# Kernel tuning notes

Hardware: AMD Instinct MI355X
Metric: run time of the kernel (lower is better)

## Reference

```python
import math
import jax, jax.numpy as jnp
from jax import lax


D_MODEL = 2048
BATCH = 1
SEQ = 8192
DEPTH = 1
DEC_BATCH = 8
DEC_SEQ = 2048

D_MIX = D_MODEL
D_RWKV = D_MIX // 2
D_DIFF = D_MIX - D_RWKV
RWKV_HEAD = 64
N_RWKV_HEADS = D_RWKV // RWKV_HEAD
DIFF_VDIM = 128
N_DIFF_HEADS = D_DIFF // DIFF_VDIM
DIFF_QK = DIFF_VDIM // 2
LORA_W = 64
LORA_A = 64
ROPE_DIMS = DIFF_QK // 4
ROPE_THETA = 500000.0
Q_BLOCK = 128
RMS_EPS = 1e-6
GN_EPS = 64e-5
DECAY_SCALE = 0.606531

SHIFT_COLS = 3 * D_RWKV + LORA_W + LORA_A
D_IN = SHIFT_COLS + D_RWKV + 4 * D_DIFF


def rms_norm(x, g, eps=RMS_EPS):
    xf = x.astype(jnp.float32)
    y = xf * lax.rsqrt(jnp.mean(xf * xf, axis=-1, keepdims=True) + eps)
    return y * g.astype(jnp.float32)


def centred_shift(z, mu):
    prev = jnp.pad(z[:, :-1], ((0, 0), (1, 0), (0, 0)))
    nxt = jnp.pad(z[:, 1:], ((0, 0), (0, 1), (0, 0)))
    return z + mu * (0.5 * (prev + nxt) - z)


def rope_partial(x):
    T = x.shape[1]
    half = ROPE_DIMS // 2
    inv = ROPE_THETA ** (-jnp.arange(half, dtype=jnp.float32) * 2.0 / ROPE_DIMS)
    ang = jnp.arange(T, dtype=jnp.float32)[:, None] * inv[None, :]
    cos = jnp.cos(ang)[None, :, None, None, :]
    sin = jnp.sin(ang)[None, :, None, None, :]
    x1 = x[..., :half]
    x2 = x[..., half:ROPE_DIMS]
    return jnp.concatenate([x1 * cos - x2 * sin, x2 * cos + x1 * sin, x[..., ROPE_DIMS:]], axis=-1)


def rwkv7_scan(r, w, k, v, kk, b, reverse):
    B, T, H, N = r.shape
    seq = tuple(jnp.moveaxis(t, 1, 0) for t in (r, w, k, v, kk, b))

    def step(S, inp):
        r_t, w_t, k_t, v_t, kk_t, b_t = inp
        sa = jnp.einsum('bhvk,bhk->bhv', S, -kk_t)
        S = S * w_t[:, :, None, :] + sa[..., None] * b_t[:, :, None, :] + v_t[..., None] * k_t[:, :, None, :]
        return S, jnp.einsum('bhvk,bhk->bhv', S, r_t)

    S0 = jnp.zeros((B, H, N, N), jnp.float32)
    _, o = lax.scan(step, S0, seq, reverse=reverse)
    return jnp.moveaxis(o, 0, 1)


def rwkv7_mixer(zs, g, w0, w_up, a0, a_up, k_k, k_a, r_k, gn_gain, gn_bias):
    B, T, _ = zs.shape
    H, N = N_RWKV_HEADS, RWKV_HEAD
    hs = lambda t: t.reshape(B, T, H, N)
    r = zs[..., :D_RWKV]
    k = zs[..., D_RWKV:2 * D_RWKV]
    v = zs[..., 2 * D_RWKV:3 * D_RWKV]
    wd = zs[..., 3 * D_RWKV:3 * D_RWKV + LORA_W]
    ad = zs[..., 3 * D_RWKV + LORA_W:]
    kk = hs(k * k_k)
    kk = kk * lax.rsqrt(jnp.maximum(jnp.sum(kk * kk, axis=-1, keepdims=True), 1e-12))
    o = jnp.zeros((B, T, H, N), jnp.float32)
    for d, rev in enumerate((False, True)):
        w = jnp.exp(-DECAY_SCALE * jax.nn.sigmoid(w0[d] + jnp.tanh(wd) @ w_up[d]))
        a = jax.nn.sigmoid(a0[d] + ad @ a_up[d])
        k_d = k * (1.0 + (a - 1.0) * k_a)
        o = o + rwkv7_scan(hs(r), hs(w), hs(k_d), hs(v), kk, hs(a) * kk, rev)
    mean = jnp.mean(o, axis=-1, keepdims=True)
    var = jnp.mean(jnp.square(o - mean), axis=-1, keepdims=True)
    on = ((o - mean) * lax.rsqrt(var + GN_EPS)).reshape(B, T, D_RWKV) * gn_gain + gn_bias
    bonus = jnp.sum(hs(r) * hs(k) * r_k, axis=-1, keepdims=True) * hs(v)
    return (on + bonus.reshape(B, T, D_RWKV)) * jax.nn.silu(g)


def diff_attn_mixer(q, k, v, g, q_gain, k_gain, lambda_qk, subln_gain, lambda_init):
    B, T, _ = q.shape
    H = N_DIFF_HEADS
    qh = rope_partial(rms_norm(q.reshape(B, T, H, 2, DIFF_QK), q_gain))
    kh = rope_partial(rms_norm(k.reshape(B, T, H, 2, DIFF_QK), k_gain))
    vh = v.reshape(B, T, H, DIFF_VDIM)
    scale = DIFF_QK ** -0.5
    lam = (jnp.exp(jnp.sum(lambda_qk[0] * lambda_qk[1])) - jnp.exp(jnp.sum(lambda_qk[2] * lambda_qk[3]))
           + lambda_init)
    nb = T // Q_BLOCK
    qb = jnp.swapaxes(qh.reshape(B, nb, Q_BLOCK, H, 2, DIFF_QK), 0, 1)

    def block(qi):
        s = jnp.einsum('bqhcd,bkhcd->bhcqk', qi, kh) * scale
        p = jax.nn.softmax(s, axis=-1)
        attn = p[:, :, 0] - lam * p[:, :, 1]
        return jnp.einsum('bhqk,bkhd->bqhd', attn, vh)

    o = jnp.swapaxes(lax.map(block, qb), 0, 1).reshape(B, T, H, DIFF_VDIM)
    o = rms_norm(o, subln_gain) * (1.0 - lambda_init)
    return o.reshape(B, T, D_DIFF) * jax.nn.silu(g)


def encoder_layer(x, lambda_init, norm_gain, w_in, mu_shift, w0, w_up, a0, a_up, k_k, k_a, r_k,
                  gn_gain, gn_bias, q_norm_gain, k_norm_gain, lambda_qk, subln_gain, w_out):
    f32 = jnp.float32
    h = rms_norm(x, norm_gain)
    proj = h @ w_in.astype(f32)
    zs = centred_shift(proj[..., :SHIFT_COLS], mu_shift.astype(f32))
    g_r = proj[..., SHIFT_COLS:SHIFT_COLS + D_RWKV]
    off = SHIFT_COLS + D_RWKV
    q_d = proj[..., off:off + D_DIFF]
    k_d = proj[..., off + D_DIFF:off + 2 * D_DIFF]
    v_d = proj[..., off + 2 * D_DIFF:off + 3 * D_DIFF]
    g_d = proj[..., off + 3 * D_DIFF:off + 4 * D_DIFF]
    y_r = rwkv7_mixer(zs, g_r, w0.astype(f32), w_up.astype(f32), a0.astype(f32), a_up.astype(f32),
                      k_k.astype(f32), k_a.astype(f32), r_k.astype(f32), gn_gain.astype(f32), gn_bias.astype(f32))
    y_d = diff_attn_mixer(q_d, k_d, v_d, g_d, q_norm_gain, k_norm_gain, lambda_qk.astype(f32),
                          subln_gain, lambda_init)
    out = jnp.concatenate([y_r, y_d], axis=-1) @ w_out.astype(f32)
    return (x.astype(f32) + out).astype(x.dtype)


def setup_inputs(seed: int = 0) -> dict:
    key = jax.random.key(seed)
    ks = jax.random.split(key, 20)
    nrm = lambda k, shape, s: s * jax.random.normal(k, shape, jnp.float32)
    return {
        'x_prompt': nrm(ks[0], (BATCH, SEQ, D_MODEL), 1.0),
        'x_sample': nrm(ks[1], (DEC_BATCH, DEC_SEQ, D_MODEL), 1.0),
        'norm_gain': 1.0 + nrm(ks[2], (DEPTH, D_MODEL), 0.02),
        'w_in': nrm(ks[3], (DEPTH, D_MODEL, D_IN), D_MODEL ** -0.5),
        'mu_shift': 0.5 + nrm(ks[4], (DEPTH, SHIFT_COLS), 0.1),
        'w0': nrm(ks[5], (DEPTH, 2, D_RWKV), 1.0),
        'w_up': nrm(ks[6], (DEPTH, 2, LORA_W, D_RWKV), 0.1 * LORA_W ** -0.5),
        'a0': nrm(ks[7], (DEPTH, 2, D_RWKV), 0.5),
        'a_up': nrm(ks[8], (DEPTH, 2, LORA_A, D_RWKV), 0.1 * LORA_A ** -0.5),
        'k_k': 0.85 + nrm(ks[9], (DEPTH, D_RWKV), 0.05),
        'k_a': 1.0 + nrm(ks[10], (DEPTH, D_RWKV), 0.05),
        'r_k': nrm(ks[11], (DEPTH, N_RWKV_HEADS, RWKV_HEAD), 0.1),
        'gn_gain': 1.0 + nrm(ks[12], (DEPTH, D_RWKV), 0.02),
        'gn_bias': nrm(ks[13], (DEPTH, D_RWKV), 0.02),
        'q_norm_gain': 1.0 + nrm(ks[14], (DEPTH, DIFF_QK), 0.02),
        'k_norm_gain': 1.0 + nrm(ks[15], (DEPTH, DIFF_QK), 0.02),
        'lambda_qk': nrm(ks[16], (DEPTH, 4, DIFF_QK), 0.1),
        'subln_gain': 1.0 + nrm(ks[17], (DEPTH, DIFF_VDIM), 0.02),
        'w_out': nrm(ks[18], (DEPTH, D_MIX, D_MODEL), D_MIX ** -0.5),
    }


def reference(x_prompt, x_sample, norm_gain, w_in, mu_shift, w0, w_up, a0, a_up, k_k, k_a, r_k,
              gn_gain, gn_bias, q_norm_gain, k_norm_gain, lambda_qk, subln_gain, w_out):
    y_prompt = x_prompt
    y_sample = x_sample
    for l in range(DEPTH):
        lambda_init = 0.8 - 0.6 * math.exp(-0.3 * l)
        params = (norm_gain[l], w_in[l], mu_shift[l], w0[l], w_up[l], a0[l], a_up[l], k_k[l], k_a[l],
                  r_k[l], gn_gain[l], gn_bias[l], q_norm_gain[l], k_norm_gain[l], lambda_qk[l],
                  subln_gain[l], w_out[l])
        y_prompt = encoder_layer(y_prompt, lambda_init, *params)
        y_sample = encoder_layer(y_sample, lambda_init, *params)
    return (y_prompt, y_sample)
```

## Files before the change

kernel.hip:

```cpp
#include <hip/hip_runtime.h>
#include <hip/hip_cooperative_groups.h>
#include <cstdio>
#include <cstdint>
namespace cg = cooperative_groups;
#define MK_N_LAUNCHES 1
namespace pg8 {
#define PG8_LAS __attribute__((address_space(3)))
typedef unsigned short bf16_t;
typedef short bf16x8 __attribute__((ext_vector_type(8)));
typedef float f32x4 __attribute__((ext_vector_type(4)));
typedef unsigned u32x4 __attribute__((ext_vector_type(4)));
constexpr int BM = 256, BK = 64, HALF = 128, HTB = HALF * BK * 2  , STAGE_BYTES = 8 * HTB, NXCD = 8, WGM = 8;

__host__ __device__ __forceinline__ int lds_byte(int r, int c) { const int st = (r >> 4) * 2 + (c >> 5), rr = r & 15, cc = c & 31, ob = rr * 64 + cc * 2; return st * 1024 + (ob ^ (((ob >> 9) & 1) << 5)); }
__host__ __device__ __forceinline__ void stage_rc(int b, int& R, int& C) { const int st = b / 1024, sb = b % 1024, swz = sb ^ (((sb >> 9) & 1) << 5); R = (st >> 1) * 16 + swz / 64; C = (st & 1) * 32 + (swz % 64) / 2; }
__host__ __device__ __forceinline__ int perm32(int rho) { const int n = rho >> 4, i = rho & 15; return 8 * (i >> 2) + 4 * n + (i & 3); }

struct Unit { int pm, pn; };
struct Gemm { const bf16_t* A; const bf16_t* Bt; int M, N, K; };

struct StaticOrder {
    int nM, nN, nwg, G, c;
    __host__ __device__ void init(int M, int N, int G_, int c_) { nM = M / BM; nN = N / BM; nwg = nM * nN; G = G_; c = c_; }
    __host__ __device__ bool next(int i, Unit& u) const {
        const long L = (long)i * G + c; if (L >= nwg) return false;
        int wgid = (int)L; { const int q = nwg / NXCD, r = nwg % NXCD, xcd = wgid % NXCD, off = wgid / NXCD; wgid = (xcd < r ? xcd * (q + 1) : r * (q + 1) + (xcd - r) * q) + off; }
        const int nig = WGM * nN, gid = wgid / nig, fm = gid * WGM, gsz = (nM - fm) < WGM ? (nM - fm) : WGM;
        u.pm = fm + ((wgid % nig) % gsz); u.pn = (wgid % nig) / gsz; return true;
    }
    __device__ __forceinline__ void a_ready(const Unit&) const {}
    __device__ __forceinline__ void done(const Unit&) const {}
};


typedef float f32x2 __attribute__((ext_vector_type(2)));
typedef __bf16 bf16x2_t __attribute__((ext_vector_type(2)));
__device__ __forceinline__ unsigned cvt_pk_bf16(float lo, float hi) { f32x2 v = {lo, hi}; bf16x2_t b = __builtin_convertvector(v, bf16x2_t); return __builtin_bit_cast(unsigned, b); }

struct EpiBf16 {
    static constexpr bool PERM = true, AFTER_DRAIN = false;
    bf16_t* O; int ldc; int nvalid;
    __device__ __forceinline__ void operator()(const f32x4 (&acc)[2][2][4][2], const Unit& u, int wr, int wc, int fr, int fq) const {
        const int row0 = u.pm * BM + wr * 64 + fr; const int col0 = u.pn * BM + wc * 32 + 8 * fq;
#pragma unroll
        for (int ai = 0; ai < 2; ++ai)
#pragma unroll
            for (int m = 0; m < 4; ++m) { bf16_t* rowp = O + (size_t)(row0 + ai * HALF + m * 16) * ldc + col0;
#pragma unroll
                for (int bj = 0; bj < 2; ++bj) { if (col0 + bj * HALF < nvalid) { const f32x4 v0 = acc[ai][bj][m][0], v1 = acc[ai][bj][m][1];
                    u32x4 w; w.x = cvt_pk_bf16(v0[0], v0[1]); w.y = cvt_pk_bf16(v0[2], v0[3]); w.z = cvt_pk_bf16(v1[0], v1[1]); w.w = cvt_pk_bf16(v1[2], v1[3]);
                    *(u32x4*)(rowp + bj * HALF) = w; } } }
    }
};
struct EpiResF32 {
    static constexpr bool PERM = false, AFTER_DRAIN = false;
    const float* xp; const float* xs; float* out;
    __device__ __forceinline__ void operator()(const f32x4 (&acc)[2][2][4][2], const Unit& u, int wr, int wc, int fr, int fq) const {
        const int row0 = u.pm * BM + wr * 64 + fr; const int col0 = u.pn * BM + wc * 32 + 4 * fq;
        const float* xb = (u.pm * BM < 8192) ? xp : (xs - (size_t)8192 * 2048);
#pragma unroll
        for (int ai = 0; ai < 2; ++ai)
#pragma unroll
            for (int m = 0; m < 4; ++m) { const size_t off = (size_t)(row0 + ai * HALF + m * 16) * 2048 + col0;
#pragma unroll
                for (int bj = 0; bj < 2; ++bj)
#pragma unroll
                    for (int n = 0; n < 2; ++n) { const f32x4 xv = *(const f32x4*)(xb + off + bj * HALF + n * 16); *(f32x4*)(out + off + bj * HALF + n * 16) = xv + acc[ai][bj][m][n]; } }
    }
};
template <class Epi, class Sched, bool ALIGN_EPI = false, bool SP2 = false>
__device__ __forceinline__ void gemm_phase(PG8_LAS unsigned char* lds, const Gemm g, const Sched& S, const Epi& E) {
    const int tid = threadIdx.x, wid = __builtin_amdgcn_readfirstlane(tid >> 6), lane = tid & 63, wr = wid >> 2, wc = wid & 3, fr = lane & 15, fq = lane >> 4;
    const int K = g.K, nt = K / BK;
    unsigned voffA[2], voffB[2];
#pragma unroll
    for (int i = 0; i < 2; ++i) { int R, C; stage_rc(tid * 16 + i * 8192, R, C); const int Rb = Epi::PERM ? ((R & ~31) + perm32(R & 31)) : R;
        voffA[i] = (unsigned)(R * K + C) * 2u; voffB[i] = (unsigned)(Rb * K + C) * 2u; }
    const size_t kstep = (size_t)(BK * 2);
    const size_t hstep = (size_t)HALF * K * 2;
    const size_t tstep = 2 * hstep;
    const unsigned ldsw = (unsigned)wid * 1024u;
    const int aoff = lds_byte(wr * 64 + fr, fq * 8), boff = lds_byte(wc * 32 + fr, fq * 8);
#define PG8_SA(b, h) (((b) * 2 + (h)) * HTB)
#define PG8_SB(b, h) ((4 + (b) * 2 + (h)) * HTB)
#define PG8_STAGE(bufoff, gbase, voff) do { _Pragma("unroll") for (int _i = 0; _i < 2; ++_i) \
        __builtin_amdgcn_global_load_lds((const unsigned*)((const char*)(gbase) + (voff)[_i]), (PG8_LAS unsigned*)(lds + (bufoff) + ldsw + _i * 8192), 16, 0, 0); } while (0)
#define PG8_LDA(dst, b, h) do { _Pragma("unroll") for (int m = 0; m < 4; ++m) _Pragma("unroll") for (int k = 0; k < 2; ++k) dst[m][k] = *(const PG8_LAS bf16x8*)(lds + PG8_SA(b, h) + aoff + m * 2048 + k * 1024); } while (0)
#define PG8_LDB(dst, b, h) do { _Pragma("unroll") for (int n = 0; n < 2; ++n) _Pragma("unroll") for (int k = 0; k < 2; ++k) dst[n][k] = *(const PG8_LAS bf16x8*)(lds + PG8_SB(b, h) + boff + n * 2048 + k * 1024); } while (0)
#define PG8_MMA(ai, bj, At, Bt) do { __builtin_amdgcn_s_setprio(1); _Pragma("unroll") for (int m = 0; m < 4; ++m) _Pragma("unroll") for (int n = 0; n < 2; ++n) _Pragma("unroll") for (int k = 0; k < 2; ++k) \
        acc[ai][bj][m][n] = __builtin_amdgcn_mfma_f32_16x16x32_bf16(Bt[n][k], At[m][k], acc[ai][bj][m][n], 0, 0, 0); __builtin_amdgcn_s_setprio(0); } while (0)
#define PG8_WAIT_V(n) asm volatile("s_waitcnt vmcnt(" #n ")" ::: "memory")
#define PG8_WAIT_L(n) asm volatile("s_waitcnt lgkmcnt(" #n ")" ::: "memory")
#define PG8_BAR __builtin_amdgcn_s_barrier()
#define PG8_SCHED __builtin_amdgcn_sched_barrier(0)
    Unit cur, nxt; int ui = 0;
    if (!S.next(0, cur)) return;
    f32x4 acc[2][2][4][2];
#pragma unroll
    for (int a = 0; a < 2; ++a)
#pragma unroll
        for (int b = 0; b < 2; ++b)
#pragma unroll
            for (int m = 0; m < 4; ++m)
#pragma unroll
                for (int n = 0; n < 2; ++n) acc[a][b][m][n] = (f32x4){0.f, 0.f, 0.f, 0.f};
    bf16x8 At[4][2], B0[2][2], B1[2][2];
    const char* cA = (const char*)g.A + (size_t)cur.pm * tstep; const char* cB = (const char*)g.Bt + (size_t)cur.pn * tstep;
    S.a_ready(cur);
    if constexpr (SP2) {
        PG8_STAGE(PG8_SB(0, 0), cB, voffB); PG8_STAGE(PG8_SB(0, 1), cB + hstep, voffB); PG8_STAGE(PG8_SA(0, 0), cA, voffA); PG8_STAGE(PG8_SA(0, 1), cA + hstep, voffA);
        if (wr == 1) PG8_BAR;
        PG8_WAIT_V(2); PG8_BAR;
        PG8_STAGE(PG8_SB(1, 0), cB + kstep, voffB); PG8_STAGE(PG8_SA(1, 0), cA + kstep, voffA); PG8_STAGE(PG8_SB(1, 1), cB + hstep + kstep, voffB);
        PG8_WAIT_V(6); PG8_BAR;
    } else {
        PG8_STAGE(PG8_SB(0, 0), cB, voffB); PG8_STAGE(PG8_SA(0, 0), cA, voffA); PG8_STAGE(PG8_SB(0, 1), cB + hstep, voffB); PG8_STAGE(PG8_SA(0, 1), cA + hstep, voffA);
        if (wr == 1) PG8_BAR;
        PG8_WAIT_V(4); PG8_BAR;
        PG8_STAGE(PG8_SB(1, 0), cB + kstep, voffB); PG8_STAGE(PG8_SA(1, 0), cA + kstep, voffA); PG8_STAGE(PG8_SB(1, 1), cB + hstep + kstep, voffB);
        PG8_WAIT_V(6); PG8_BAR;
    }
    for (;;) {
        const bool has_next = S.next(ui + 1, nxt);
        const char* nA = has_next ? (const char*)g.A + (size_t)nxt.pm * tstep : cA; const char* nB = has_next ? (const char*)g.Bt + (size_t)nxt.pn * tstep : cB;
        for (int t = 0; t < nt; t += 2) {
            const bool last = (t == nt - 2);
            const char* a1 = cA + (size_t)(t + 1) * kstep;
            const char* a2 = last ? nA : cA + (size_t)(t + 2) * kstep; const char* b2 = last ? nB : cB + (size_t)(t + 2) * kstep;
            const char* a3 = a2 + kstep; const char* b3 = b2 + kstep;
            if (last && has_next) S.a_ready(nxt);
            if constexpr (SP2) {
            PG8_LDB(B0, 0, 0); PG8_LDB(B1, 0, 1); PG8_SCHED; PG8_LDA(At, 0, 0); PG8_STAGE(PG8_SA(1, 1), a1 + hstep, voffA);
            PG8_WAIT_V(8); PG8_WAIT_L(0); PG8_BAR; PG8_MMA(0, 0, At, B0); PG8_MMA(0, 1, At, B1); PG8_BAR; PG8_SCHED;
            PG8_LDA(At, 0, 1); PG8_STAGE(PG8_SB(0, 0), b2, voffB); PG8_STAGE(PG8_SB(0, 1), b2 + hstep, voffB); PG8_STAGE(PG8_SA(0, 0), a2, voffA);
// ... 104 lines not shown
    for (int j = 0; j < 4; ++j) { const int n = (lane >> 3) + 8 * j; const LAS float* s = scr + (8 * c) * 33 + n;
        v4u o; o.x = pk2(s[0 * 33], s[1 * 33]); o.y = pk2(s[2 * 33], s[3 * 33]); o.z = pk2(s[4 * 33], s[5 * 33]); o.w = pk2(s[6 * 33], s[7 * 33]);
        *(v4u*)(WT + (size_t)(n0 + n) * K + k0 + 8 * c) = o; }
    asm volatile("s_waitcnt lgkmcnt(0)" ::: "memory");
}
__device__ __forceinline__ void rms_row_to_bf16(const float* xrow, const float* gain, bf16* orow, int lane) {
    const f32x4* xr = (const f32x4*)xrow + lane; const f32x4* gr = (const f32x4*)gain + lane;
    f32x4 v[8]; float s = 0.f;
#pragma unroll
    for (int j = 0; j < 8; ++j) { v[j] = xr[64 * j]; s += (v[j].x * v[j].x + v[j].y * v[j].y) + (v[j].z * v[j].z + v[j].w * v[j].w); }
    const float rstd = rsqrtf(wave_sum(s) * (1.f / DM) + 1e-6f);
    unsigned long long* o8 = (unsigned long long*)orow + lane;
#pragma unroll
    for (int j = 0; j < 8; ++j) { const f32x4 g = gr[64 * j];
        o8[64 * j] = (unsigned long long)pk2(v[j].x * rstd * g.x, v[j].y * rstd * g.y) | ((unsigned long long)pk2(v[j].z * rstd * g.z, v[j].w * rstd * g.w) << 32); }
}
__device__ __forceinline__ void p0_prologue(const Args& a, LAS unsigned char* lds, int tid, int wave, int lane) {
    LAS float* scr = (LAS float*)(lds + wave * 16384);
    const int gw = blockIdx.x * NWAVES + wave, NGW = gridDim.x * NWAVES;
    bf16* Win_t = (bf16*)(a.ws + WS_WIN); bf16* Wout_t = (bf16*)(a.ws + WS_WOUT); bf16* XN = (bf16*)a.out;
    constexpr int I_IN = (DM / 64) * (DIN / 32), I_OUT = (DM / 64) * (DM / 32);
    for (int it = gw; it < I_IN + I_OUT; it += NGW) {
        if (it < I_IN) p0_transpose_item(a.in[3], DM, DIN, Win_t, scr, it, lane);
        else p0_transpose_item(a.in[18], DM, DM, Wout_t, scr, it - I_IN, lane);
    }
    { v4u* z = (v4u*)(Win_t + (size_t)DIN * DM); const v4u zero = {0u, 0u, 0u, 0u};
      for (int i = blockIdx.x * NTHREADS + tid; i < (DINP - DIN) * DM * 2 / 16; i += gridDim.x * NTHREADS) z[i] = zero; }
    for (int m = gw; m < MTOK; m += NGW) {
        const float* xrow = m < 8192 ? a.in[0] + (size_t)m * DM : a.in[1] + (size_t)(m - 8192) * DM;
        rms_row_to_bf16(xrow, a.in[2], XN + (size_t)m * DM, lane);
    }
}

__device__ __forceinline__ float dpp_sum16(float v) {
    v += __builtin_bit_cast(float, __builtin_amdgcn_update_dpp(0, __builtin_bit_cast(int, v), 0xB1, 0xf, 0xf, true));
    v += __builtin_bit_cast(float, __builtin_amdgcn_update_dpp(0, __builtin_bit_cast(int, v), 0x4E, 0xf, 0xf, true));
    v += __builtin_bit_cast(float, __builtin_amdgcn_update_dpp(0, __builtin_bit_cast(int, v), 0x141, 0xf, 0xf, true));
    v += __builtin_bit_cast(float, __builtin_amdgcn_update_dpp(0, __builtin_bit_cast(int, v), 0x140, 0xf, 0xf, true));
    return v;
}
__device__ __forceinline__ float dpp_xor2(float v) { return __builtin_bit_cast(float, __builtin_amdgcn_update_dpp(0, __builtin_bit_cast(int, v), 0x4E, 0xf, 0xf, true)); }
__device__ __forceinline__ void attn_prep(const Args& a, LAS unsigned char* lds, int wave, int lane) {
    bf16* PROJ = (bf16*)(a.ws + WS_PROJ); bf16* VT = (bf16*)a.out;
    const int vec = lane >> 4, c16 = lane & 15;
    const f32x4 gain4 = *(const f32x4*)((vec < 2 ? a.in[14] : a.in[15]) + c16 * 4);
    const float oscale = vec < 2 ? QSCALE : 1.f;
    const int vcol = (vec < 2 ? C_QD : C_KD) + (vec & 1) * 64 + c16 * 4;
    f32x4 invf4;
#pragma unroll
    for (int j = 0; j < 4; ++j) invf4[j] = exp2f(-(float)((c16 & 1) * 4 + j) * 2.3664460711655218f) * 0.15915494309189535f;
    const float sgn = (c16 & 2) ? 1.f : -1.f;
    LAS unsigned char* tile = lds + wave * 16640;
    const int gw = blockIdx.x * NWAVES + wave, NGW = gridDim.x * NWAVES;
    for (int item = gw; item < 8 * 384; item += NGW) {
        const int hd = item / 384, gblk = item % 384, mb = gblk * 64;
        const int tpos0 = mb < 8192 ? mb : ((mb - 8192) & 2047);
#pragma unroll 2
        for (int tok = 0; tok < 64; ++tok) {
            bf16* p = PROJ + (size_t)(mb + tok) * DIN + hd * 128 + vcol;
            f32x4 x = unpk4(*(const v2u*)p);
            const float ss = dpp_sum16((x.x * x.x + x.y * x.y) + (x.z * x.z + x.w * x.w));
            x = x * (rsqrtf(ss * (1.f / 64) + 1e-6f) * oscale) * gain4;
            const float tf = (float)(tpos0 + tok);
            f32x4 xr;
#pragma unroll
            for (int j = 0; j < 4; ++j) { float rev = tf * invf4[j]; rev -= floorf(rev);
                const float cs = __builtin_amdgcn_cosf(rev), sn = __builtin_amdgcn_sinf(rev) * sgn;
                xr[j] = x[j] * cs + dpp_xor2(x[j]) * sn; }
            if (c16 < 4) x = xr;
            v2u w; w.x = pk2(x.x, x.y); w.y = pk2(x.z, x.w);
            *(v2u*)p = w;
        }
#pragma unroll 4
        for (int it = 0; it < 16; ++it) { const int id = it * 64 + lane, r = id >> 4, ch = id & 15;
            const v4u val = *(const v4u*)(PROJ + (size_t)(mb + r) * DIN + C_VD + hd * 128 + ch * 8);
            LAS unsigned* dst = (LAS unsigned*)(tile + r * 260 + ch * 16); dst[0] = val.x; dst[1] = val.y; dst[2] = val.z; dst[3] = val.w; }
        asm volatile("s_waitcnt lgkmcnt(0)" ::: "memory");
#pragma unroll 8
        for (int d = 0; d < 128; ++d) { const bf16 v = *(const LAS bf16*)(tile + lane * 260 + d * 2); VT[(size_t)(hd * 128 + d) * MTOK + mb + lane] = v; }
        asm volatile("s_waitcnt lgkmcnt(0)" ::: "memory");
    }
}

constexpr int TC = 32, ZSTR = 1040;
constexpr int LB_KK = 0, LB_WW = LB_KK + TC * 256, LB_BB = LB_WW + TC * 256, LB_KD = LB_BB + TC * 256, LB_RR = LB_KD + TC * 256, LB_VV = LB_RR + TC * 256, LB_OUT = LB_VV + TC * 256,
              LB_ZS = LB_OUT + TC * 256  , LB_RAW = LB_ZS + TC * ZSTR  , RAWB = (TC + 2) * 640, LB_MU = LB_RAW + 2 * RAWB, LB_END = LB_MU + 1280;
static_assert(LB_END <= LDS_BYTES - 64, "scan LDS");
typedef float f32x2v __attribute__((ext_vector_type(2)));
template <int LPR> __device__ __forceinline__ float dpp_sum_row(float v) {
    v += __builtin_bit_cast(float, __builtin_amdgcn_update_dpp(0, __builtin_bit_cast(int, v), 0xB1, 0xf, 0xf, true));
    v += __builtin_bit_cast(float, __builtin_amdgcn_update_dpp(0, __builtin_bit_cast(int, v), 0x4E, 0xf, 0xf, true));
    v += __builtin_bit_cast(float, __builtin_amdgcn_update_dpp(0, __builtin_bit_cast(int, v), 0x141, 0xf, 0xf, true));
    if (LPR == 16) v += __builtin_bit_cast(float, __builtin_amdgcn_update_dpp(0, __builtin_bit_cast(int, v), 0x140, 0xf, 0xf, true));
    return v;
}
__device__ __forceinline__ float fast_sigmoid(float x) { return __builtin_amdgcn_rcpf(1.0f + __expf(-x)); }
#define LDS_BARRIER() asm volatile("s_waitcnt lgkmcnt(0)\n\ts_barrier" ::: "memory")
template <int DIR, int RPW>
__device__ __forceinline__ void scan_unit(const Args& a, LAS unsigned char* lds, int seq, int h, int half, int tid_in) {
    constexpr int LPR = 64 / RPW, KS = RPW, NP = KS / 2, OSTR = 8 * RPW;
    int tid = tid_in; asm volatile("" : "+v"(tid));
    const int lane = tid & 63, wave = __builtin_amdgcn_readfirstlane(tid >> 6);
    const bf16* PROJ = (const bf16*)(a.ws + WS_PROJ);
    bf16* OD = (bf16*)((unsigned char*)a.out + (DIR ? DO_OB : DO_OF));
    const int m0 = seq == 0 ? 0 : 8192 + (seq - 1) * 2048, T = seq == 0 ? 8192 : 2048, nch = T / TC;
    const int rbase = RPW == 4 ? half * 32 : 0;
    const int sb_t = tid >> 4, c16 = tid & 15;
    if (tid < 320) { const int g = tid >> 6, c = tid & 63; const int gc = g < 3 ? g * 1024 + h * 64 + c : (g == 3 ? C_WD + c : C_AD + c); ((LAS float*)(lds + LB_MU))[tid] = a.in[4][gc]; }
    const f32x4 kk4c = *(const f32x4*)(a.in[9] + h * 64 + c16 * 4);
    const int mat = wave >> 2, nt4 = wave & 3, quad = lane >> 4, l15 = lane & 15, ncol = h * 64 + nt4 * 16 + l15;
    const float c0v = (mat == 0 ? a.in[5] : a.in[7])[DIR * 1024 + ncol], kav = a.in[10][ncol];
    bf16x8 bfr[2];
    { const float* UP = (mat == 0 ? a.in[6] : a.in[8]) + (size_t)DIR * 64 * 1024 + ncol;
#pragma unroll
      for (int ks = 0; ks < 2; ++ks) { float x[8];
#pragma unroll
          for (int j = 0; j < 8; ++j) x[j] = UP[(size_t)(ks * 32 + quad * 8 + j) * 1024];
          v4u p; p.x = pk2(x[0], x[1]); p.y = pk2(x[2], x[3]); p.z = pk2(x[4], x[5]); p.w = pk2(x[6], x[7]); bfr[ks] = __builtin_bit_cast(bf16x8, p); } }
    int crr[3], ccol[3], coff[3]; bool cval[3];
#pragma unroll
    for (int i = 0; i < 3; ++i) { const int ch = tid + 512 * i; cval[i] = ch < (TC + 2) * 40; const int rr = ch / 40, rem = ch % 40, g = rem >> 3, c8 = rem & 7;
        crr[i] = rr; ccol[i] = (g < 3 ? g * 1024 + h * 64 : (g == 3 ? C_WD : C_AD)) + c8 * 8; coff[i] = LB_RAW + rr * 640 + (g * 64 + c8 * 8) * 2; }
    f32x2v S[NP];
#pragma unroll
    for (int j = 0; j < NP; ++j) S[j] = (f32x2v){0.f, 0.f};
    const int rowl = lane / LPR, kq = lane % LPR, vrow = rbase + wave * RPW + rowl;
    const LAS unsigned char* opb = lds + kq * (KS * 4);
    const LAS unsigned char* vvb = lds + LB_VV + vrow * 4;
    LAS float* outp = (LAS float*)(lds + LB_OUT) + wave * RPW + rowl;
    v4u pre[3];
#define SCAN_LOAD(cc) do { const int t0_ = (DIR ? nch - 1 - (cc) : (cc)) * TC; _Pragma("unroll") for (int i = 0; i < 3; ++i) { const int t_ = t0_ - 1 + crr[i]; \
        const bool ok_ = cval[i] && t_ >= 0 && t_ < T; v4u z_ = {0u, 0u, 0u, 0u}; if (ok_) z_ = *(const v4u*)(PROJ + (size_t)(m0 + t_) * DIN + ccol[i]); pre[i] = z_; } } while (0)
#define SHIFT_GROUP(g, rawb) do { const LAS unsigned char* rp = lds + LB_RAW + (rawb) * RAWB + sb_t * 640 + ((g) * 64 + c16 * 4) * 2; \
        const v2u wp = *(const LAS v2u*)rp, wz = *(const LAS v2u*)(rp + 640), wn = *(const LAS v2u*)(rp + 1280); \
        const f32x4 mu4 = *(const LAS f32x4*)(lds + LB_MU + ((g) * 64 + c16 * 4) * 4); \
        const f32x4 z = unpk4(wz), zp = unpk4(wp), zn = unpk4(wn); \
        f32x4 zs = z + mu4 * (0.5f * (zp + zn) - z); \
        if ((g) == 3) { _Pragma("unroll") for (int j = 0; j < 4; ++j) zs[j] = 1.f - 2.f * __builtin_amdgcn_rcpf(__expf(2.f * zs[j]) + 1.f); } \
        *(LAS f32x4*)(lds + ((g) == 0 ? LB_RR + sb_t * 256 : (g) == 2 ? LB_VV + sb_t * 256 : LB_ZS + sb_t * ZSTR + ((g) == 1 ? 0 : (g) == 3 ? 256 : 512)) + c16 * 16) = zs; \
        if ((g) == 1) { const f32x4 kr = zs * kk4c; const float ss = dpp_sum_row<16>((kr.x * kr.x + kr.y * kr.y) + (kr.z * kr.z + kr.w * kr.w)); \
            *(LAS f32x4*)(lds + LB_ZS + sb_t * ZSTR + 768 + c16 * 16) = kr * rsqrtf(fmaxf(ss, 1e-12f)); } } while (0)
    SCAN_LOAD(0);
#pragma unroll
    for (int i = 0; i < 3; ++i) if (cval[i]) *(LAS v4u*)(lds + coff[i]) = pre[i];
    LDS_BARRIER();
    if (nch > 1) SCAN_LOAD(1);
    SHIFT_GROUP(1, 0); SHIFT_GROUP(3, 0); SHIFT_GROUP(4, 0);
    LDS_BARRIER();
#pragma nounroll
    for (int c = 0; c < nch; ++c) {
        const int cur = c & 1;
        if (c + 1 < nch) {
#pragma unroll
            for (int i = 0; i < 3; ++i) if (cval[i]) *(LAS v4u*)(lds + coff[i] + (cur ^ 1) * RAWB) = pre[i]; }
        if (c + 2 < nch) SCAN_LOAD(c + 2);
        SHIFT_GROUP(0, cur); SHIFT_GROUP(2, cur);
#pragma unroll
        for (int mt = 0; mt < 2; ++mt) { f32x4 acc = {0.f, 0.f, 0.f, 0.f};
#pragma unroll
            for (int ks = 0; ks < 2; ++ks) { const LAS unsigned char* ap = lds + LB_ZS + (mt * 16 + l15) * ZSTR + (64 + mat * 64 + ks * 32 + quad * 8) * 4;
                const f32x4 x0 = *(const LAS f32x4*)ap, x1 = *(const LAS f32x4*)(ap + 16);
                v4u p; p.x = pk2(x0.x, x0.y); p.y = pk2(x0.z, x0.w); p.z = pk2(x1.x, x1.y); p.w = pk2(x1.z, x1.w);
                acc = __builtin_amdgcn_mfma_f32_16x16x32_bf16(__builtin_bit_cast(bf16x8, p), bfr[ks], acc, 0, 0, 0); }
#pragma unroll
            for (int j = 0; j < 4; ++j) { const int t = mt * 16 + quad * 4 + j, n = nt4 * 16 + l15; const float sg = fast_sigmoid(acc[j] + c0v);
                if (mat == 0) *(LAS float*)(lds + LB_WW + t * 256 + n * 4) = __expf(-0.606531f * sg);
                else { const float kv = *(const LAS float*)(lds + LB_ZS + t * ZSTR + n * 4), kkv = *(const LAS float*)(lds + LB_ZS + t * ZSTR + 768 + n * 4);
                    *(LAS float*)(lds + LB_KD + t * 256 + n * 4) = kv * (1.f + (sg - 1.f) * kav); *(LAS float*)(lds + LB_BB + t * 256 + n * 4) = sg * kkv; *(LAS float*)(lds + LB_KK + t * 256 + n * 4) = kkv; } } }
        if (c > 0 && tid < TC * RPW) { const int t0p = (DIR ? nch - c : c - 1) * TC;
            const int t = tid / RPW, q8 = tid % RPW; const LAS float* o = (const LAS float*)(lds + LB_OUT) + t * OSTR + q8 * 8;
            v4u w; w.x = pk2(o[0], o[1]); w.y = pk2(o[2], o[3]); w.z = pk2(o[4], o[5]); w.w = pk2(o[6], o[7]);
            *(v4u*)(OD + (size_t)(m0 + t0p + t) * 1024 + h * 64 + rbase + q8 * 8) = w; }
        LDS_BARRIER();
        {
#define SC_LD(tt, KK2, W2, B2, KD2, R2, VV) do { _Pragma("unroll") for (int q_ = 0; q_ < NP; ++q_) { KK2[q_] = *(const LAS f32x2v*)(gb + LB_KK + (tt) * 256 + q_ * 8); W2[q_] = *(const LAS f32x2v*)(gb + LB_WW + (tt) * 256 + q_ * 8); \
            B2[q_] = *(const LAS f32x2v*)(gb + LB_BB + (tt) * 256 + q_ * 8); KD2[q_] = *(const LAS f32x2v*)(gb + LB_KD + (tt) * 256 + q_ * 8); R2[q_] = *(const LAS f32x2v*)(gb + LB_RR + (tt) * 256 + q_ * 8); } VV = *(const LAS float*)(gv + (tt) * 256); } while (0)
            f32x2v kk2[NP], w2[NP], b2[NP], kd2[NP], r2[NP]; float vv;
            { const int tf = DIR ? TC - 1 : 0; const LAS unsigned char* gb = opb + tf * 256; const LAS unsigned char* gv = vvb + tf * 256; SC_LD(0, kk2, w2, b2, kd2, r2, vv); }
#pragma nounroll
            for (int so = 0; so < 4; ++so) {
                constexpr int bias = DIR ? 1 : 0;
                const int tbase = (DIR ? TC - 8 - 8 * so : 8 * so) - bias;
                const LAS unsigned char* gb = opb + tbase * 256; const LAS unsigned char* gv = vvb + tbase * 256;
                LAS float* go = outp + tbase * OSTR;
#pragma unroll
                for (int j = 0; j < 8; ++j) { const int tj = (DIR ? 7 - j : j) + bias, tn = DIR ? tj - 1 : tj + 1;
                    f32x2v nkk2[NP], nw2[NP], nb2[NP], nkd2[NP], nr2[NP]; float nvv = vv;
#pragma unroll
                    for (int q = 0; q < NP; ++q) { nkk2[q] = kk2[q]; nw2[q] = w2[q]; nb2[q] = b2[q]; nkd2[q] = kd2[q]; nr2[q] = r2[q]; }
                    if (j < 7 || so < 3) SC_LD(tn, nkk2, nw2, nb2, nkd2, nr2, nvv);
                    f32x2v acc = S[0] * kk2[0];
#pragma unroll
                    for (int q = 1; q < NP; ++q) acc = S[q] * kk2[q] + acc;
                    const float sa = -dpp_sum_row<LPR>(acc.x + acc.y);
                    const f32x2v sa2 = {sa, sa}, vv2 = {vv, vv};
#pragma unroll
                    for (int q = 0; q < NP; ++q) S[q] = S[q] * w2[q] + (vv2 * kd2[q] + sa2 * b2[q]);
                    f32x2v oc = S[0] * r2[0];
#pragma unroll
                    for (int q = 1; q < NP; ++q) oc = S[q] * r2[q] + oc;
                    go[tj * OSTR] = dpp_sum_row<LPR>(oc.x + oc.y);
                    vv = nvv;
#pragma unroll
                    for (int q = 0; q < NP; ++q) { kk2[q] = nkk2[q]; w2[q] = nw2[q]; b2[q] = nb2[q]; kd2[q] = nkd2[q]; r2[q] = nr2[q]; }
                }
            }
#undef SC_LD
        }
        if (c + 1 < nch) { SHIFT_GROUP(1, cur ^ 1); SHIFT_GROUP(3, cur ^ 1); SHIFT_GROUP(4, cur ^ 1); }
        LDS_BARRIER();
    }
    if (tid < TC * RPW) { const int t0p = (DIR ? 0 : nch - 1) * TC;
        const int t = tid / RPW, q8 = tid % RPW; const LAS float* o = (const LAS float*)(lds + LB_OUT) + t * OSTR + q8 * 8;
        v4u w; w.x = pk2(o[0], o[1]); w.y = pk2(o[2], o[3]); w.z = pk2(o[4], o[5]); w.w = pk2(o[6], o[7]);
        *(v4u*)(OD + (size_t)(m0 + t0p + t) * 1024 + h * 64 + rbase + q8 * 8) = w; }
#undef SHIFT_GROUP
#undef SCAN_LOAD
}

constexpr int QSTR = 272, KSTR = 144, VSTR = 136;
constexpr int A_QOFF = 0, A_KOFF = 256 * QSTR, A_KBUF = 64 * KSTR, A_VOFF = A_KOFF + 2 * A_KBUF, A_VBUF = 128 * VSTR, A_END = A_VOFF + 2 * A_VBUF;
static_assert(A_END <= LDS_BYTES - 64, "attention LDS");
#define MFMA32(a_, b_, c_) __builtin_amdgcn_mfma_f32_32x32x16_bf16((a_), (b_), (c_), 0, 0, 0)
__device__ __forceinline__ bf16x8 pack8(const f32x16& p, int b) {
    v4u w; w.x = pk2(p[b], p[b + 1]); w.y = pk2(p[b + 2], p[b + 3]); w.z = pk2(p[b + 4], p[b + 5]); w.w = pk2(p[b + 6], p[b + 7]); return __builtin_bit_cast(bf16x8, w);
}
__device__ __forceinline__ void attn_qk(f32x16& p0, f32x16& p1, const LAS unsigned char* qrow, const LAS unsigned char* Kb, const f32x16& negm) {
#pragma unroll
    for (int s = 0; s < 4; ++s) {
        const bf16x8 qf = *(const LAS bf16x8*)(qrow + s * 32);
        const bf16x8 a0 = *(const LAS bf16x8*)(Kb + s * 32), a1 = *(const LAS bf16x8*)(Kb + 32 * KSTR + s * 32);
        if (s == 0) { p0 = MFMA32(a0, qf, negm); p1 = MFMA32(a1, qf, negm); }
        else { p0 = MFMA32(a0, qf, p0); p1 = MFMA32(a1, qf, p1); }
    }
}
__device__ __forceinline__ void attn_exp(f32x16& p0, f32x16& p1, float M2, float& lsum, bf16x8 (&pf)[4]) {
    float ls = 0.f;
#pragma unroll
    for (int r = 0; r < 16; ++r) { p0[r] = __builtin_amdgcn_exp2f(p0[r]); p1[r] = __builtin_amdgcn_exp2f(p1[r]); ls += p0[r] + p1[r]; }
    lsum += ls;
    pf[0] = pack8(p0, 0); pf[1] = pack8(p0, 8); pf[2] = pack8(p1, 0); pf[3] = pack8(p1, 8);
}
__device__ __forceinline__ void attn_pv(f32x16 (&o)[4], const LAS unsigned char* Vb, const bf16x8 (&pf)[4]) {
    s16x4 lo[4], hi[4];
#pragma unroll
    for (int s2 = 0; s2 < 4; ++s2) { lo[s2] = *(const LAS s16x4*)(Vb + s2 * 32); hi[s2] = *(const LAS s16x4*)(Vb + s2 * 32 + 16); }
#pragma unroll
    for (int db = 0; db < 4; ++db) {
        s16x4 nlo[4], nhi[4];
#pragma unroll
        for (int s2 = 0; s2 < 4; ++s2) { nlo[s2] = lo[s2]; nhi[s2] = hi[s2]; }
        if (db < 3) {
#pragma unroll
            for (int s2 = 0; s2 < 4; ++s2) { nlo[s2] = *(const LAS s16x4*)(Vb + (db + 1) * 32 * VSTR + s2 * 32); nhi[s2] = *(const LAS s16x4*)(Vb + (db + 1) * 32 * VSTR + s2 * 32 + 16); } }
        __builtin_amdgcn_sched_barrier(0);
#pragma unroll
        for (int s2 = 0; s2 < 4; ++s2) o[db] = MFMA32(__builtin_shufflevector(lo[s2], hi[s2], 0, 1, 2, 3, 4, 5, 6, 7), pf[s2], o[db]);
        __builtin_amdgcn_sched_barrier(0);
#pragma unroll
        for (int s2 = 0; s2 < 4; ++s2) { lo[s2] = nlo[s2]; hi[s2] = nhi[s2]; }
    }
}
__device__ __forceinline__ void attn_unit(const Args& a, LAS unsigned char* lds, int seq, int hd, int qblk, int tid_in, float M2, float lam) {
    int tid = tid_in; asm volatile("" : "+v"(tid));
    const int lane = tid & 63, wave = __builtin_amdgcn_readfirstlane(tid >> 6);
    const bf16* PROJ = (const bf16*)(a.ws + WS_PROJ); const bf16* VT = (const bf16*)a.out; bf16* CONCAT = (bf16*)(a.ws + WS_CONCAT);
    const int m0 = seq == 0 ? 0 : 8192 + (seq - 1) * 2048, T = seq == 0 ? 8192 : 2048, nkt = T / 64;
    const int i = lane & 31, hh = lane >> 5;
    const int mq0 = m0 + qblk * 256 + wave * 32;
#pragma unroll
    for (int it = 0; it < 8; ++it) { const int id = it * 64 + lane, r = id >> 4, ch = id & 15;
        const v4u v = *(const v4u*)(PROJ + (size_t)(mq0 + r) * DIN + C_QD + hd * 128 + ch * 8);
        *(LAS v4u*)(lds + A_QOFF + (wave * 32 + r) * QSTR + ch * 16) = v; }
    const bf16* vsrc[2]; int vdst[2];
#pragma unroll
    for (int j = 0; j < 2; ++j) { const int id = tid + 512 * j, d = id >> 3, ch = id & 7; vsrc[j] = VT + (size_t)(hd * 128 + d) * MTOK + m0 + ch * 8; vdst[j] = A_VOFF + d * VSTR + ch * 16; }
    const int kdst = A_KOFF + (tid >> 3) * KSTR + (tid & 7) * 16;
    const int qoff = A_QOFF + (wave * 32 + i) * QSTR + hh * 16;
    f32x16 negm;
#pragma unroll
    for (int r = 0; r < 16; ++r) negm[r] = -M2;
    asm volatile("" : "+v"(negm));
    v4u* const stash = (v4u*)(a.ws + WS_END) + ((size_t)blockIdx.x * NTHREADS + tid_in) * 8;
#pragma nounroll
    for (int c = 0; c < 2; ++c) {
        const bf16* ksrc = PROJ + (size_t)(m0 + (tid >> 3)) * DIN + C_KD + hd * 128 + c * 64 + (tid & 7) * 8;
        v4u kreg, vreg[2];
        kreg = *(const v4u*)ksrc;
#pragma unroll
        for (int j = 0; j < 2; ++j) vreg[j] = *(const v4u*)vsrc[j];
        *(LAS v4u*)(lds + kdst) = kreg;
#pragma unroll
        for (int j = 0; j < 2; ++j) { *(LAS v2u*)(lds + vdst[j]) = (v2u){vreg[j].x, vreg[j].y}; *(LAS v2u*)(lds + vdst[j] + 8) = (v2u){vreg[j].z, vreg[j].w}; }
        kreg = *(const v4u*)(ksrc + (size_t)64 * DIN);
        *(LAS v4u*)(lds + kdst + A_KBUF) = kreg;
        LDS_BARRIER();
        f32x16 o[4];
#pragma unroll
        for (int db = 0; db < 4; ++db)
// ... 264 lines not shown
```

Before: 3.251 ms.

## Drop double-buffered shift staging in RWKV scan and use nontemporal bf16 epilogue stores

The RWKV scan unit no longer double-buffers the raw token-shift tile or spreads shift-group computation across the previous chunk's scan. All five shift groups are computed up front for each chunk, kk is written straight into its final LDS slot, and the output write-back now happens inside the loop right after each chunk. This shrinks the scan's LDS footprint and removes overlapped work, which may lower pipelining but simplifies the schedule. Separately, the bf16 GEMM epilogue switches to nontemporal stores to reduce cache pollution.

```diff
diff --git a/kernel.hip b/kernel.hip
--- a/kernel.hip
+++ b/kernel.hip
@@ -49,7 +49,7 @@
 #pragma unroll
                 for (int bj = 0; bj < 2; ++bj) { if (col0 + bj * HALF < nvalid) { const f32x4 v0 = acc[ai][bj][m][0], v1 = acc[ai][bj][m][1];
                     u32x4 w; w.x = cvt_pk_bf16(v0[0], v0[1]); w.y = cvt_pk_bf16(v0[2], v0[3]); w.z = cvt_pk_bf16(v1[0], v1[1]); w.w = cvt_pk_bf16(v1[2], v1[3]);
-                    *(u32x4*)(rowp + bj * HALF) = w; } } }
+                    __builtin_nontemporal_store(w, (u32x4*)(rowp + bj * HALF)); } } }
     }
 };
 struct EpiResF32 {
@@ -320,9 +320,9 @@
     }
 }
 
-constexpr int TC = 32, ZSTR = 1040;
+constexpr int TC = 32, ZSTR = 784;
 constexpr int LB_KK = 0, LB_WW = LB_KK + TC * 256, LB_BB = LB_WW + TC * 256, LB_KD = LB_BB + TC * 256, LB_RR = LB_KD + TC * 256, LB_VV = LB_RR + TC * 256, LB_OUT = LB_VV + TC * 256,
-              LB_ZS = LB_OUT + TC * 256  , LB_RAW = LB_ZS + TC * ZSTR  , RAWB = (TC + 2) * 640, LB_MU = LB_RAW + 2 * RAWB, LB_END = LB_MU + 1280;
+              LB_ZS = LB_OUT + TC * 256  , LB_RAW = LB_ZS + TC * ZSTR, LB_MU = LB_RAW + (TC + 2) * 640, LB_END = LB_MU + 1280;
 static_assert(LB_END <= LDS_BYTES - 64, "scan LDS");
 typedef float f32x2v __attribute__((ext_vector_type(2)));
 template <int LPR> __device__ __forceinline__ float dpp_sum_row(float v) {
@@ -369,30 +369,29 @@
     v4u pre[3];
 #define SCAN_LOAD(cc) do { const int t0_ = (DIR ? nch - 1 - (cc) : (cc)) * TC; _Pragma("unroll") for (int i = 0; i < 3; ++i) { const int t_ = t0_ - 1 + crr[i]; \
         const bool ok_ = cval[i] && t_ >= 0 && t_ < T; v4u z_ = {0u, 0u, 0u, 0u}; if (ok_) z_ = *(const v4u*)(PROJ + (size_t)(m0 + t_) * DIN + ccol[i]); pre[i] = z_; } } while (0)
-#define SHIFT_GROUP(g, rawb) do { const LAS unsigned char* rp = lds + LB_RAW + (rawb) * RAWB + sb_t * 640 + ((g) * 64 + c16 * 4) * 2; \
-        const v2u wp = *(const LAS v2u*)rp, wz = *(const LAS v2u*)(rp + 640), wn = *(const LAS v2u*)(rp + 1280); \
-        const f32x4 mu4 = *(const LAS f32x4*)(lds + LB_MU + ((g) * 64 + c16 * 4) * 4); \
-        const f32x4 z = unpk4(wz), zp = unpk4(wp), zn = unpk4(wn); \
-        f32x4 zs = z + mu4 * (0.5f * (zp + zn) - z); \
-        if ((g) == 3) { _Pragma("unroll") for (int j = 0; j < 4; ++j) zs[j] = 1.f - 2.f * __builtin_amdgcn_rcpf(__expf(2.f * zs[j]) + 1.f); } \
-        *(LAS f32x4*)(lds + ((g) == 0 ? LB_RR + sb_t * 256 : (g) == 2 ? LB_VV + sb_t * 256 : LB_ZS + sb_t * ZSTR + ((g) == 1 ? 0 : (g) == 3 ? 256 : 512)) + c16 * 16) = zs; \
-        if ((g) == 1) { const f32x4 kr = zs * kk4c; const float ss = dpp_sum_row<16>((kr.x * kr.x + kr.y * kr.y) + (kr.z * kr.z + kr.w * kr.w)); \
-            *(LAS f32x4*)(lds + LB_ZS + sb_t * ZSTR + 768 + c16 * 16) = kr * rsqrtf(fmaxf(ss, 1e-12f)); } } while (0)
     SCAN_LOAD(0);
 #pragma unroll
     for (int i = 0; i < 3; ++i) if (cval[i]) *(LAS v4u*)(lds + coff[i]) = pre[i];
     LDS_BARRIER();
     if (nch > 1) SCAN_LOAD(1);
-    SHIFT_GROUP(1, 0); SHIFT_GROUP(3, 0); SHIFT_GROUP(4, 0);
-    LDS_BARRIER();
 #pragma nounroll
     for (int c = 0; c < nch; ++c) {
-        const int cur = c & 1;
-        if (c + 1 < nch) {
-#pragma unroll
-            for (int i = 0; i < 3; ++i) if (cval[i]) *(LAS v4u*)(lds + coff[i] + (cur ^ 1) * RAWB) = pre[i]; }
-        if (c + 2 < nch) SCAN_LOAD(c + 2);
-        SHIFT_GROUP(0, cur); SHIFT_GROUP(2, cur);
+        const int t0 = (DIR ? nch - 1 - c : c) * TC;
+#pragma unroll
+        for (int g = 0; g < 5; ++g) {
+            const LAS unsigned char* rp = lds + LB_RAW + sb_t * 640 + (g * 64 + c16 * 4) * 2;
+            const v2u wp = *(const LAS v2u*)rp, wz = *(const LAS v2u*)(rp + 640), wn = *(const LAS v2u*)(rp + 1280);
+            const f32x4 mu4 = *(const LAS f32x4*)(lds + LB_MU + (g * 64 + c16 * 4) * 4);
+            const f32x4 z = {bflo(wz.x), bfhi(wz.x), bflo(wz.y), bfhi(wz.y)}, zp = {bflo(wp.x), bfhi(wp.x), bflo(wp.y), bfhi(wp.y)}, zn = {bflo(wn.x), bfhi(wn.x), bflo(wn.y), bfhi(wn.y)};
+            f32x4 zs = z + mu4 * (0.5f * (zp + zn) - z);
+            if (g == 3) {
+#pragma unroll
+                for (int j = 0; j < 4; ++j) zs[j] = 1.f - 2.f * __builtin_amdgcn_rcpf(__expf(2.f * zs[j]) + 1.f); }
+            *(LAS f32x4*)(lds + (g == 0 ? LB_RR + sb_t * 256 : g == 2 ? LB_VV + sb_t * 256 : LB_ZS + sb_t * ZSTR + (g == 1 ? 0 : g == 3 ? 256 : 512)) + c16 * 16) = zs;
+            if (g == 1) { const f32x4 kr = zs * kk4c; const float ss = dpp_sum_row<16>((kr.x * kr.x + kr.y * kr.y) + (kr.z * kr.z + kr.w * kr.w));
+                *(LAS f32x4*)(lds + LB_KK + sb_t * 256 + c16 * 16) = kr * rsqrtf(fmaxf(ss, 1e-12f)); }
+        }
+        LDS_BARRIER();
 #pragma unroll
         for (int mt = 0; mt < 2; ++mt) { f32x4 acc = {0.f, 0.f, 0.f, 0.f};
 #pragma unroll
@@ -403,12 +402,8 @@
 #pragma unroll
             for (int j = 0; j < 4; ++j) { const int t = mt * 16 + quad * 4 + j, n = nt4 * 16 + l15; const float sg = fast_sigmoid(acc[j] + c0v);
                 if (mat == 0) *(LAS float*)(lds + LB_WW + t * 256 + n * 4) = __expf(-0.606531f * sg);
-                else { const float kv = *(const LAS float*)(lds + LB_ZS + t * ZSTR + n * 4), kkv = *(const LAS float*)(lds + LB_ZS + t * ZSTR + 768 + n * 4);
-                    *(LAS float*)(lds + LB_KD + t * 256 + n * 4) = kv * (1.f + (sg - 1.f) * kav); *(LAS float*)(lds + LB_BB + t * 256 + n * 4) = sg * kkv; *(LAS float*)(lds + LB_KK + t * 256 + n * 4) = kkv; } } }
-        if (c > 0 && tid < TC * RPW) { const int t0p = (DIR ? nch - c : c - 1) * TC;
-            const int t = tid / RPW, q8 = tid % RPW; const LAS float* o = (const LAS float*)(lds + LB_OUT) + t * OSTR + q8 * 8;
-            v4u w; w.x = pk2(o[0], o[1]); w.y = pk2(o[2], o[3]); w.z = pk2(o[4], o[5]); w.w = pk2(o[6], o[7]);
-            *(v4u*)(OD + (size_t)(m0 + t0p + t) * 1024 + h * 64 + rbase + q8 * 8) = w; }
+                else { const float kv = *(const LAS float*)(lds + LB_ZS + t * ZSTR + n * 4);
+                    *(LAS float*)(lds + LB_KD + t * 256 + n * 4) = kv * (1.f + (sg - 1.f) * kav); *(LAS float*)(lds + LB_BB + t * 256 + n * 4) = sg * *(const LAS float*)(lds + LB_KK + t * 256 + n * 4); } } }
         LDS_BARRIER();
         {
 #define SC_LD(tt, KK2, W2, B2, KD2, R2, VV) do { _Pragma("unroll") for (int q_ = 0; q_ < NP; ++q_) { KK2[q_] = *(const LAS f32x2v*)(gb + LB_KK + (tt) * 256 + q_ * 8); W2[q_] = *(const LAS f32x2v*)(gb + LB_WW + (tt) * 256 + q_ * 8); \
@@ -445,14 +440,15 @@
             }
 #undef SC_LD
         }
-        if (c + 1 < nch) { SHIFT_GROUP(1, cur ^ 1); SHIFT_GROUP(3, cur ^ 1); SHIFT_GROUP(4, cur ^ 1); }
+        if (c + 1 < nch) {
+#pragma unroll
+            for (int i = 0; i < 3; ++i) if (cval[i]) *(LAS v4u*)(lds + coff[i]) = pre[i]; }
         LDS_BARRIER();
-    }
-    if (tid < TC * RPW) { const int t0p = (DIR ? 0 : nch - 1) * TC;
-        const int t = tid / RPW, q8 = tid % RPW; const LAS float* o = (const LAS float*)(lds + LB_OUT) + t * OSTR + q8 * 8;
-        v4u w; w.x = pk2(o[0], o[1]); w.y = pk2(o[2], o[3]); w.z = pk2(o[4], o[5]); w.w = pk2(o[6], o[7]);
-        *(v4u*)(OD + (size_t)(m0 + t0p + t) * 1024 + h * 64 + rbase + q8 * 8) = w; }
-#undef SHIFT_GROUP
+        if (c + 2 < nch) SCAN_LOAD(c + 2);
+        if (tid < TC * RPW) { const int t = tid / RPW, q8 = tid % RPW; const LAS float* o = (const LAS float*)(lds + LB_OUT) + t * OSTR + q8 * 8;
+            v4u w; w.x = pk2(o[0], o[1]); w.y = pk2(o[2], o[3]); w.z = pk2(o[4], o[5]); w.w = pk2(o[6], o[7]);
+            *(v4u*)(OD + (size_t)(m0 + t0 + t) * 1024 + h * 64 + rbase + q8 * 8) = w; }
+    }
 #undef SCAN_LOAD
 }
 
```

After: 3.241 ms. Within noise of the previous version (-0.3%).
